# Kernel optimization log

Hardware: AMD Instinct MI355X
Metric: run time of the kernel (lower is better)

The kernel has to match this reference:

```python
"""Hybrid parallel-head-group decoder layer (Hymba-style integration).

One layer = one adaLN-modulated pre-RMSNorm mixer sub-layer. A single combined
input projection feeds two head groups that read the same normalised input:
  A) chunked causal spatial-gating MLP (gMLP SGU, chunks of 128, per-head 128x128
     lower-triangular position-mixing matrices),
  B) DSA-style sparse attention: a lightning indexer (relu scores, per-query head
     weights) selects k = min(256, SEQ/4) causal keys per query, which are gathered
     and attended with GQA + QK-norm + shared T5 relative-position bias.
Each branch is widened Mamba-style with a SiLU gate path. Branch outputs are
RMS-normalised, gated, concatenated over head groups and sent through one output
projection; the residual update is gated by the adaLN gate.

Inputs:  x (BATCH, SEQ, D_MODEL) float32, c (BATCH, D_MODEL) float32, parameters.
Output:  (BATCH, SEQ, D_MODEL) float32.
"""
import math
import jax, jax.numpy as jnp
from jax import lax
import numpy as np

D_MODEL = 4096
BATCH = 4
SEQ = 2048
DEPTH = 1

MIX_WIDTH = D_MODEL
W_A = MIX_WIDTH // 2
W_B = MIX_WIDTH - W_A
CHUNK = 128
A_HEADS = 16
A_HEAD_DIM = W_A // A_HEADS
HEAD_DIM = 128
B_HEADS = W_B // HEAD_DIM
B_KV_HEADS = 4
B_GROUP = B_HEADS // B_KV_HEADS
IDX_HEADS = 32
IDX_DIM = 128
TOPK_MAX = 256
Q_BLOCK = 128
NUM_BUCKETS = 32
MAX_DISTANCE = 128
EPS = 1e-6
NEG = -1e30

IN_SPLITS = (W_A, W_A, W_A,
             W_B, B_KV_HEADS * HEAD_DIM, B_KV_HEADS * HEAD_DIM, W_B,
             IDX_HEADS * IDX_DIM, IDX_DIM, IDX_HEADS)
N_IN = sum(IN_SPLITS)


def rms_norm(x, g):
    xf = x.astype(jnp.float32)
    y = xf * lax.rsqrt(jnp.mean(xf * xf, axis=-1, keepdims=True) + EPS)
    return (y * g.astype(jnp.float32)).astype(x.dtype)


def layer_norm(x, g, b):
    xf = x.astype(jnp.float32)
    mu = jnp.mean(xf, axis=-1, keepdims=True)
    var = jnp.mean(jnp.square(xf - mu), axis=-1, keepdims=True)
    y = (xf - mu) * lax.rsqrt(var + EPS)
    return (y * g.astype(jnp.float32) + b.astype(jnp.float32)).astype(x.dtype)


def t5_bucket(dist):
    """Unidirectional T5 bucket of causal distance dist = t - s >= 0."""
    max_exact = NUM_BUCKETS // 2
    n = jnp.maximum(dist, 0)
    nf = jnp.maximum(n, 1).astype(jnp.float32)
    large = max_exact + (jnp.log(nf / max_exact) / math.log(MAX_DISTANCE / max_exact)
                         * (NUM_BUCKETS - max_exact)).astype(jnp.int32)
    large = jnp.minimum(large, NUM_BUCKETS - 1)
    return jnp.where(n < max_exact, n, large)


def chunked_sgu(u, v, ln_v_g, ln_v_b, w_s, b_s):
    """u, v: (B, S, W_A) -> (B, S, W_A); causal spatial gating within 128-chunks."""
    B, S, _ = u.shape
    u = jax.nn.gelu(u)
    v = layer_norm(jax.nn.gelu(v), ln_v_g, ln_v_b)
    n_chunks = S // CHUNK
    v = v.reshape(B, n_chunks, CHUNK, A_HEADS, A_HEAD_DIM)
    u = u.reshape(B, n_chunks, CHUNK, A_HEADS, A_HEAD_DIM)
    ws = w_s * jnp.tril(jnp.ones((CHUNK, CHUNK), w_s.dtype))[None]
    sp = jnp.einsum('hts,bnshc->bnthc', ws, v) + b_s.T[None, None, :, :, None]
    return (u * sp).reshape(B, S, W_A)


def sparse_attention(q, k, v, q_idx, k_idx, w_idx, rel_bias, k_sel):
    """q (B,S,HB,DH), k/v (B,S,KV,DH), q_idx (B,S,HI,DI), k_idx (B,S,DI), w_idx (B,S,HI)."""
    B, S = q.shape[:2]
    n_blocks = S // Q_BLOCK
    s_pos = jnp.arange(S)
    qg = q.reshape(B, S, B_KV_HEADS, B_GROUP, HEAD_DIM)
    gather = jax.vmap(lambda seq, ids: seq[ids])
    k_idx32 = k_idx.astype(jnp.float32)

    def block(i):
        t0 = i * Q_BLOCK
        qb = lax.dynamic_slice_in_dim(qg, t0, Q_BLOCK, axis=1)
        qib = lax.dynamic_slice_in_dim(q_idx, t0, Q_BLOCK, axis=1)
        wib = lax.dynamic_slice_in_dim(w_idx, t0, Q_BLOCK, axis=1)
        t_pos = t0 + jnp.arange(Q_BLOCK)
        dots = jnp.einsum('bqhd,bsd->bqhs', qib.astype(jnp.float32), k_idx32)
        score = jnp.einsum('bqh,bqhs->bqs', wib.astype(jnp.float32), jax.nn.relu(dots))
        causal = s_pos[None, :] <= t_pos[:, None]
        score = jnp.where(causal[None], score, -jnp.inf)
        _, sel = lax.top_k(score, k_sel)
        valid = sel <= t_pos[None, :, None]
        ks = gather(k, sel)
        vs = gather(v, sel)
        logits = jnp.einsum('bqgrd,bqkgd->bqgrk', qb, ks).astype(jnp.float32) * (HEAD_DIM ** -0.5)
        bias = rel_bias[t5_bucket(t_pos[None, :, None] - sel)].astype(jnp.float32)
        bias = bias.reshape(B, Q_BLOCK, k_sel, B_KV_HEADS, B_GROUP).transpose(0, 1, 3, 4, 2)
        logits = jnp.where(valid[:, :, None, None, :], logits + bias, NEG)
        p = jax.nn.softmax(logits, axis=-1).astype(vs.dtype)
        o = jnp.einsum('bqgrk,bqkgd->bqgrd', p, vs)
        return o.reshape(B, Q_BLOCK, W_B)

    out = lax.map(block, jnp.arange(n_blocks))
    return out.transpose(1, 0, 2, 3).reshape(B, S, W_B)


def hybrid_layer(x, c, w_ada, b_ada, norm_g, w_in, ln_v_g, ln_v_b, w_s, b_s,
                 q_norm_g, k_norm_g, out_norm_a_g, out_norm_b_g, w_out, rel_bias, k_sel):
    B, S, D = x.shape
    mod = jax.nn.silu(c) @ w_ada + b_ada
    shift, scale, gate = jnp.split(mod, 3, axis=-1)
    h = rms_norm(x, norm_g) * (1 + scale[:, None, :]) + shift[:, None, :]
    z = h @ w_in
    offs = np.cumsum(IN_SPLITS)[:-1].tolist()
    uA, vA, gA, qB, kB, vB, gB, qI, kI, wI = jnp.split(z, offs, axis=-1)
    yA = chunked_sgu(uA, vA, ln_v_g, ln_v_b, w_s, b_s)
    q = rms_norm(qB.reshape(B, S, B_HEADS, HEAD_DIM), q_norm_g)
    k = rms_norm(kB.reshape(B, S, B_KV_HEADS, HEAD_DIM), k_norm_g)
    v = vB.reshape(B, S, B_KV_HEADS, HEAD_DIM)
    q_idx = qI.reshape(B, S, IDX_HEADS, IDX_DIM)
    w_idx = wI * (IDX_HEADS ** -0.5 * IDX_DIM ** -0.5)
    yB = sparse_attention(q, k, v, q_idx, kI, w_idx, rel_bias, k_sel)
    yA = rms_norm(yA, out_norm_a_g) * jax.nn.silu(gA)
    yB = rms_norm(yB, out_norm_b_g) * jax.nn.silu(gB)
    y = jnp.concatenate([yA, yB], axis=-1) @ w_out
    return x + gate[:, None, :] * y


def setup_inputs(seed: int = 0) -> dict:
    key = jax.random.key(seed)
    ks = jax.random.split(key, 16)
    f = jnp.float32
    nrm = lambda k, shape: jax.random.normal(k, shape, f)
    return {
        "x": nrm(ks[0], (BATCH, SEQ, D_MODEL)),
        "c": nrm(ks[1], (BATCH, D_MODEL)),
        "w_ada": nrm(ks[2], (DEPTH, D_MODEL, 3 * D_MODEL)) * (0.5 * D_MODEL ** -0.5),
        "b_ada": nrm(ks[3], (DEPTH, 3 * D_MODEL)) * 0.01,
        "norm_g": 1.0 + 0.02 * nrm(ks[4], (DEPTH, D_MODEL)),
        "w_in": nrm(ks[5], (DEPTH, D_MODEL, N_IN)) * D_MODEL ** -0.5,
        "ln_v_g": 1.0 + 0.02 * nrm(ks[6], (DEPTH, W_A)),
        "ln_v_b": 0.02 * nrm(ks[7], (DEPTH, W_A)),
        "w_s": nrm(ks[8], (DEPTH, A_HEADS, CHUNK, CHUNK)) * (0.5 * CHUNK ** -0.5),
        "b_s": 1.0 + 0.1 * nrm(ks[9], (DEPTH, A_HEADS, CHUNK)),
        "q_norm_g": 1.0 + 0.02 * nrm(ks[10], (DEPTH, HEAD_DIM)),
        "k_norm_g": 1.0 + 0.02 * nrm(ks[11], (DEPTH, HEAD_DIM)),
        "rel_bias": 0.5 * nrm(ks[12], (NUM_BUCKETS, B_HEADS)),
        "out_norm_a_g": 1.0 + 0.02 * nrm(ks[13], (DEPTH, W_A)),
        "out_norm_b_g": 1.0 + 0.02 * nrm(ks[14], (DEPTH, W_B)),
        "w_out": nrm(ks[15], (DEPTH, MIX_WIDTH, D_MODEL)) * MIX_WIDTH ** -0.5,
    }


def reference(x, c, w_ada, b_ada, norm_g, w_in, ln_v_g, ln_v_b, w_s, b_s,
              q_norm_g, k_norm_g, rel_bias, out_norm_a_g, out_norm_b_g, w_out):
    k_sel = min(TOPK_MAX, x.shape[1] // 4)
    for l in range(DEPTH):
        x = hybrid_layer(x, c, w_ada[l], b_ada[l], norm_g[l], w_in[l], ln_v_g[l], ln_v_b[l],
                         w_s[l], b_s[l], q_norm_g[l], k_norm_g[l], out_norm_a_g[l],
                         out_norm_b_g[l], w_out[l], rel_bias, k_sel)
    return x
```

## Files before the change

kernel.hip:

```cpp
#include <hip/hip_runtime.h>
#include <hip/hip_cooperative_groups.h>
#include <cstdio>
#include <cstdint>
namespace cg = cooperative_groups;

#define LAS __attribute__((address_space(3)))
typedef _Float16 h8 __attribute__((ext_vector_type(8)));
typedef _Float16 h4 __attribute__((ext_vector_type(4)));
typedef _Float16 h2 __attribute__((ext_vector_type(2)));
typedef float f32x2 __attribute__((ext_vector_type(2)));
typedef float f32x4 __attribute__((ext_vector_type(4)));
typedef float f32x16 __attribute__((ext_vector_type(16)));
typedef unsigned u32x2 __attribute__((ext_vector_type(2)));
typedef unsigned u32x4 __attribute__((ext_vector_type(4)));

constexpr int NB = 4, SEQ = 2048, DM = 4096, NT = NB * SEQ;
constexpr int NZ = 15520, NZP = 15616;
constexpr int C_U = 0, C_V = 2048, C_GA = 4096, C_QB = 6144, C_KB = 8192, C_VB = 8704, C_GB = 9216, C_QI = 11264, C_KI = 15360, C_WI = 15488;
constexpr float EPS = 1e-6f;
constexpr int TOPK = 256;
constexpr int KSPLIT = 16;

constexpr size_t MiB = 1u << 20;
constexpr size_t WS_WTIN = 1 * MiB;
// ... 3 lines not shown
constexpr size_t WS_V = 251 * MiB;
constexpr size_t WS_GA = 283 * MiB;
constexpr size_t WS_QB = 315 * MiB;
constexpr size_t WS_KB = 347 * MiB;
constexpr size_t WS_VV = 355 * MiB;
constexpr size_t WS_GB = 363 * MiB;
constexpr size_t WS_QI = 395 * MiB;
constexpr size_t WS_KI = 459 * MiB;
constexpr size_t WS_WI = 463 * MiB;
constexpr size_t WS_MODP = 464 * MiB;
constexpr size_t WS_MOD = 467 * MiB;
constexpr size_t WS_VSTAT = 468 * MiB;
constexpr size_t WS_MASK = 470 * MiB;
constexpr size_t WS_Y = 472 * MiB;
constexpr size_t WS_SSQA = 536 * MiB;
constexpr size_t WS_SSQB = 537 * MiB;
constexpr size_t WS_KN = 538 * MiB;
constexpr size_t WS_WS16 = 546 * MiB;
constexpr size_t WS_END = 547 * MiB;

constexpr int LDS_BYTES = 147456;
constexpr int LDS_X = 131072;

__device__ __forceinline__ float wave_sum(float v) {
#pragma unroll
    for (int o = 1; o < 64; o <<= 1) v += __shfl_xor(v, o);
    return v;
}
__device__ __forceinline__ float wave_max(float v) {
#pragma unroll
    for (int o = 1; o < 64; o <<= 1) v = fmaxf(v, __shfl_xor(v, o));
    return v;
}
__device__ __forceinline__ unsigned pk_h2(float lo, float hi) { h2 v = {(_Float16)lo, (_Float16)hi}; return __builtin_bit_cast(unsigned, v); }
__device__ __forceinline__ float fast_exp(float x) { return __builtin_amdgcn_exp2f(x * 1.44269504089f); }
__device__ __forceinline__ float gelu_tanh(float x) {
    const float u = 1.5957691216f * (x + 0.044715f * x * x * x);
    return x * __builtin_amdgcn_rcpf(1.0f + fast_exp(-u));
}
__device__ __forceinline__ float relu1(float x) { float r; asm("v_max_f32 %0, 0, %1" : "=v"(r) : "v"(x)); return r; }
__device__ __forceinline__ float silu_f(float x) { return x * __builtin_amdgcn_rcpf(1.0f + fast_exp(-x)); }
__device__ __forceinline__ unsigned cvtpk_bf16(float lo, float hi) { unsigned r; asm volatile("v_cvt_pk_bf16_f32 %0, %1, %2" : "=v"(r) : "v"(lo), "v"(hi)); return r; }

namespace pg8 {
constexpr int BM = 256, BK = 64, HALF = 128, HTB = HALF * BK * 2, STAGE_BYTES = 8 * HTB, NXCD = 8, WGM = 8;
__host__ __device__ __forceinline__ int lds_byte(int r, int c) { const int st = (r >> 4) * 2 + (c >> 5), rr = r & 15, cc = c & 31, ob = rr * 64 + cc * 2; return st * 1024 + (ob ^ (((ob >> 9) & 1) << 5)); }
__host__ __device__ __forceinline__ void stage_rc(int b, int& R, int& C) { const int st = b / 1024, sb = b % 1024, swz = sb ^ (((sb >> 9) & 1) << 5); R = (st >> 1) * 16 + swz / 64; C = (st & 1) * 32 + (swz % 64) / 2; }
__host__ __device__ __forceinline__ int perm32(int rho) { const int n = rho >> 4, i = rho & 15; return 8 * (i >> 2) + 4 * n + (i & 3); }
struct Unit { int pm, pn; };
struct Gemm { const _Float16* A; const _Float16* Bt; int M, N, K; };
struct StaticOrder {
    int nM, nN, nwg, G, c;
    __host__ __device__ void init(int M, int N, int G_, int c_) { nM = M / BM; nN = N / BM; nwg = nM * nN; G = G_; c = c_; }
    __host__ __device__ bool next(int i, Unit& u) const {
        const long L = (long)i * G + c; if (L >= nwg) return false;
        int wgid = (int)L; { const int q = nwg / NXCD, r = nwg % NXCD, xcd = wgid % NXCD, off = wgid / NXCD; wgid = (xcd < r ? xcd * (q + 1) : r * (q + 1) + (xcd - r) * q) + off; }
        const int nig = WGM * nN, gid = wgid / nig, fm = gid * WGM, gsz = (nM - fm) < WGM ? (nM - fm) : WGM;
        u.pm = fm + ((wgid % nig) % gsz); u.pn = (wgid % nig) / gsz; return true;
    }
};

template <class Epi, bool ALIGN_EPI = true, bool SP2 = true>
__device__ __forceinline__ void gemm_phase(LAS unsigned char* lds, const Gemm g, const StaticOrder& S, const Epi& E) {
    const int tid = threadIdx.x, wid = __builtin_amdgcn_readfirstlane(tid >> 6), lane = tid & 63, wr = wid >> 2, wc = wid & 3, fr = lane & 15, fq = lane >> 4;
    const int K = g.K, nt = K / BK;
    unsigned voffA[2], voffB[2];
#pragma unroll
    for (int i = 0; i < 2; ++i) { int R, C; stage_rc(tid * 16 + i * 8192, R, C); const int Rb = Epi::PERM ? ((R & ~31) + perm32(R & 31)) : R;
        voffA[i] = (unsigned)(R * K + C) * 2u; voffB[i] = (unsigned)(Rb * K + C) * 2u; }
    const size_t kstep = (size_t)(BK * 2);
    const size_t hstep = (size_t)HALF * K * 2;
    const size_t tstep = 2 * hstep;
    const unsigned ldsw = (unsigned)wid * 1024u;
    const int aoff = lds_byte(wr * 64 + fr, fq * 8), boff = lds_byte(wc * 32 + fr, fq * 8);
#define PG8_SA(b, h) (((b) * 2 + (h)) * HTB)
#define PG8_SB(b, h) ((4 + (b) * 2 + (h)) * HTB)
#define PG8_STAGE(bufoff, gbase, voff) do { _Pragma("unroll") for (int _i = 0; _i < 2; ++_i) \
        __builtin_amdgcn_global_load_lds((const unsigned*)((const char*)(gbase) + (voff)[_i]), (LAS unsigned*)(lds + (bufoff) + ldsw + _i * 8192), 16, 0, 0); } while (0)
#define PG8_LDA(dst, b, h) do { _Pragma("unroll") for (int m = 0; m < 4; ++m) _Pragma("unroll") for (int k = 0; k < 2; ++k) dst[m][k] = *(const LAS h8*)(lds + PG8_SA(b, h) + aoff + m * 2048 + k * 1024); } while (0)
#define PG8_LDB(dst, b, h) do { _Pragma("unroll") for (int n = 0; n < 2; ++n) _Pragma("unroll") for (int k = 0; k < 2; ++k) dst[n][k] = *(const LAS h8*)(lds + PG8_SB(b, h) + boff + n * 2048 + k * 1024); } while (0)
#define PG8_MMA(ai, bj, At, Bt) do { __builtin_amdgcn_s_setprio(1); _Pragma("unroll") for (int m = 0; m < 4; ++m) _Pragma("unroll") for (int n = 0; n < 2; ++n) _Pragma("unroll") for (int k = 0; k < 2; ++k) \
        acc[ai][bj][m][n] = __builtin_amdgcn_mfma_f32_16x16x32_f16(Bt[n][k], At[m][k], acc[ai][bj][m][n], 0, 0, 0); __builtin_amdgcn_s_setprio(0); } while (0)
#define PG8_WAIT_V(n) asm volatile("s_waitcnt vmcnt(" #n ")" ::: "memory")
#define PG8_WAIT_L(n) asm volatile("s_waitcnt lgkmcnt(" #n ")" ::: "memory")
#define PG8_BAR __builtin_amdgcn_s_barrier()
#define PG8_SCHED __builtin_amdgcn_sched_barrier(0)
    Unit cur, nxt; int ui = 0;
    if (!S.next(0, cur)) return;
    f32x4 acc[2][2][4][2];
#pragma unroll
    for (int a = 0; a < 2; ++a)
#pragma unroll
        for (int b = 0; b < 2; ++b)
#pragma unroll
            for (int m = 0; m < 4; ++m)
#pragma unroll
                for (int n = 0; n < 2; ++n) acc[a][b][m][n] = (f32x4){0.f, 0.f, 0.f, 0.f};
    h8 At[4][2], B0[2][2], B1[2][2];
    const char* cA = (const char*)g.A + (size_t)cur.pm * tstep; const char* cB = (const char*)g.Bt + (size_t)cur.pn * tstep;
    if constexpr (Epi::HAS_MID) E.begin(cur, ui, lds);
    if constexpr (SP2) {
        PG8_STAGE(PG8_SB(0, 0), cB, voffB); PG8_STAGE(PG8_SB(0, 1), cB + hstep, voffB); PG8_STAGE(PG8_SA(0, 0), cA, voffA); PG8_STAGE(PG8_SA(0, 1), cA + hstep, voffA);
        if (wr == 1) PG8_BAR;
        PG8_WAIT_V(2); PG8_BAR;
        PG8_STAGE(PG8_SB(1, 0), cB + kstep, voffB); PG8_STAGE(PG8_SA(1, 0), cA + kstep, voffA); PG8_STAGE(PG8_SB(1, 1), cB + hstep + kstep, voffB);
        PG8_WAIT_V(6); PG8_BAR;
    } else {
        PG8_STAGE(PG8_SB(0, 0), cB, voffB); PG8_STAGE(PG8_SA(0, 0), cA, voffA); PG8_STAGE(PG8_SB(0, 1), cB + hstep, voffB); PG8_STAGE(PG8_SA(0, 1), cA + hstep, voffA);
        if (wr == 1) PG8_BAR;
        PG8_WAIT_V(4); PG8_BAR;
        PG8_STAGE(PG8_SB(1, 0), cB + kstep, voffB); PG8_STAGE(PG8_SA(1, 0), cA + kstep, voffA); PG8_STAGE(PG8_SB(1, 1), cB + hstep + kstep, voffB);
        PG8_WAIT_V(6); PG8_BAR;
    }
    for (;;) {
        const bool has_next = S.next(ui + 1, nxt);
// ... 130 lines not shown
                    } else if (bj == 0) {
                        *(u32x4*)(dst + (size_t)row * 128 + cl) = w;
                    } else if (wc == 0) {
                        float* wp = WI + (size_t)row * 32 + 8 * fq;
                        *(f32x4*)wp = (f32x4){v[0], v[1], v[2], v[3]} * 0.015625f;
                        *(f32x4*)(wp + 4) = (f32x4){v[4], v[5], v[6], v[7]} * 0.015625f;
                    }
                }
                if (stats) {
                    s1 += __shfl_xor(s1, 16); s1 += __shfl_xor(s1, 32);
                    s2 += __shfl_xor(s2, 16); s2 += __shfl_xor(s2, 32);
                    if (fq == 0) VSTAT[(size_t)row * 32 + (pn - 8) * 4 + wc] = (f32x2){s1, s2};
                }
            }
    }
};

struct EpiOut {
    static constexpr bool PERM = false, HAS_MID = true, HAS_AFTER = false;
    const float* x; float* out; const float* mod; const float* ssqa; const float* ssqb;
    __device__ __forceinline__ void begin(const pg8::Unit& u, int ui, LAS unsigned char* lds) const {
        const int tid = threadIdx.x;
        if (tid < 256) {
            const int row = u.pm * 256 + tid;
            const f32x4* pa = (const f32x4*)(ssqa + (size_t)row * 16);
            f32x4 a0 = pa[0], a1 = pa[1], a2 = pa[2], a3 = pa[3];
            const f32x4* pb = (const f32x4*)(ssqb + (size_t)row * 16);
            f32x4 b0 = pb[0], b1 = pb[1], b2 = pb[2], b3 = pb[3];
            b0 = (b0 + b1) + (b2 + b3);
            a0 = (a0 + a1) + (a2 + a3);
            const float sa = (a0[0] + a0[1]) + (a0[2] + a0[3]), sb = (b0[0] + b0[1]) + (b0[2] + b0[3]);
            const float ra = 1.0f / sqrtf(sa * (1.0f / 2048.0f) + EPS), rb = 1.0f / sqrtf(sb * (1.0f / 2048.0f) + EPS);
            LAS f32x2* F = (LAS f32x2*)(lds + LDS_X) + (ui & 1) * 256;
            F[tid] = (f32x2){ra / rb, rb};
        }
    }
    __device__ __forceinline__ void mid(f32x4 (&acc)[2][2][4][2], int ui, int wr, int fr, LAS unsigned char* lds) const {
        const LAS f32x2* F = (const LAS f32x2*)(lds + LDS_X) + (ui & 1) * 256;
#pragma unroll
        for (int ai = 0; ai < 2; ++ai)
#pragma unroll
            for (int m = 0; m < 4; ++m) {
                const float r = F[ai * 128 + wr * 64 + m * 16 + fr].x;
#pragma unroll
                for (int bj = 0; bj < 2; ++bj)
#pragma unroll
                    for (int n = 0; n < 2; ++n) acc[ai][bj][m][n] = acc[ai][bj][m][n] * r;
            }
    }
    __device__ __forceinline__ void operator()(const f32x4 (&acc)[2][2][4][2], const pg8::Unit& u, int ui, int wr, int wc, int fr, int fq, LAS unsigned char* lds) const {
        const LAS f32x2* F = (const LAS f32x2*)(lds + LDS_X) + (ui & 1) * 256;
        const int b = u.pm >> 3;
        const int col0 = u.pn * 256 + wc * 32 + 4 * fq;
        f32x4 gv[2][2];
#pragma unroll
        for (int bj = 0; bj < 2; ++bj)
#pragma unroll
            for (int n = 0; n < 2; ++n) gv[bj][n] = *(const f32x4*)(mod + (size_t)b * 3 * DM + 2 * DM + col0 + bj * 128 + n * 16);
        f32x4 xa[2][2], xb[2][2];
#define EPO_LOAD(dst, g_) do { const int rl_ = ((g_) >> 2) * 128 + wr * 64 + ((g_) & 3) * 16 + fr; const size_t off_ = (size_t)(u.pm * 256 + rl_) * DM + col0; \
        _Pragma("unroll") for (int bj = 0; bj < 2; ++bj) _Pragma("unroll") for (int n = 0; n < 2; ++n) dst[bj][n] = *(const f32x4*)(x + off_ + bj * 128 + n * 16); } while (0)
#define EPO_STORE(src, g_) do { const int rl_ = ((g_) >> 2) * 128 + wr * 64 + ((g_) & 3) * 16 + fr; const size_t off_ = (size_t)(u.pm * 256 + rl_) * DM + col0; const float rb_ = F[rl_].y; \
        _Pragma("unroll") for (int bj = 0; bj < 2; ++bj) _Pragma("unroll") for (int n = 0; n < 2; ++n) \
            __builtin_nontemporal_store(src[bj][n] + gv[bj][n] * (acc[(g_) >> 2][bj][(g_) & 3][n] * rb_), (f32x4*)(out + off_ + bj * 128 + n * 16)); } while (0)
        EPO_LOAD(xa, 0);
        EPO_LOAD(xb, 1); EPO_STORE(xa, 0); asm volatile("" ::: "memory");
        EPO_LOAD(xa, 2); EPO_STORE(xb, 1); asm volatile("" ::: "memory");
        EPO_LOAD(xb, 3); EPO_STORE(xa, 2); asm volatile("" ::: "memory");
        EPO_LOAD(xa, 4); EPO_STORE(xb, 3); asm volatile("" ::: "memory");
        EPO_LOAD(xb, 5); EPO_STORE(xa, 4); asm volatile("" ::: "memory");
        EPO_LOAD(xa, 6); EPO_STORE(xb, 5); asm volatile("" ::: "memory");
        EPO_LOAD(xb, 7); EPO_STORE(xa, 6); asm volatile("" ::: "memory");
        EPO_STORE(xb, 7);
#undef EPO_LOAD
#undef EPO_STORE
    }
};


namespace att {
typedef short bf16x8 __attribute__((ext_vector_type(8)));
typedef short s16x4 __attribute__((ext_vector_type(4)));
#define ATT_KSWZ(row, colB) ((row) * 256 + ((colB) ^ (((row) & 7) << 4)))
// ... 149 lines not shown
            if (__popcll(__ballot(key >= cand)) >= r) T = cand;
        }
        exact = (cnt_hi + __popcll(__ballot(key >= T)) == TOPK);
    }
    asm volatile("" : "+v"(T));
    if (exact) {
#pragma unroll
        for (int i = 0; i < 32; ++i) {
            const unsigned long long m = __ballot(uk[i] >= T);
            if (lane == 0) *(u32x2*)(mrow + 2 * i) = (u32x2){(unsigned)m, (unsigned)(m >> 32)};
        }
    } else {
        int cgt = 0;
#pragma unroll
        for (int i = 0; i < 32; ++i) cgt += __popcll(__ballot(uk[i] > T));
        int need = TOPK - cgt;
#pragma unroll 1
        for (int i = 0; i < 32; ++i) {
            unsigned ui = 0u;
#pragma unroll
            for (int q = 0; q < 32; ++q) ui = (q == i) ? uk[q] : ui;
            const unsigned long long gt = __ballot(ui > T);
            unsigned long long eq = __ballot(ui == T);
            int ce = __popcll(eq);
            while (ce > need) { eq &= ~(1ull << (63 - __clzll(eq))); --ce; }
            need -= ce;
            const unsigned long long m = gt | eq;
            if (lane == 0) *(u32x2*)(mrow + 2 * i) = (u32x2){(unsigned)m, (unsigned)(m >> 32)};
        }
    }
}

struct GmlpPar { const float* ln_v_g; const float* ln_v_b; const float* b_s; const float* out_norm_a_g; };
__device__ __forceinline__ void gmlp_unit(int un, const _Float16* UBl, const _Float16* VBl, const _Float16* GABl, const _Float16* WS16, const f32x2* VSTAT, _Float16* Y, float* SSQA,
                                          const GmlpPar a, LAS unsigned char* lds, int tid, int lane, int wave) {
    LAS _Float16* vnT = (LAS _Float16*)lds;
    LAS float* sp = (LAS float*)(lds + 34816);
    LAS float* mu = (LAS float*)(lds + 34816 + 67584);
    const int r32 = lane & 31, hi = lane >> 5, tb = wave >> 1, chalf = wave & 1;
    const int hh = un & 15, nchk = (un >> 4) & 15, b = un >> 8;
    const int tok0 = b * SEQ + nchk * 128, c0 = hh * 128;
    const size_t tile = (size_t)((b * 16 + nchk) * 16 + hh) * 16384;
    const int tq = tid >> 5, cq = tid & 31;
    const int stt = tid >> 2, spart = tid & 3;
    f32x2 stv[8];
    { const f32x2* vp = VSTAT + (size_t)(tok0 + stt) * 32 + spart * 8;
#pragma unroll
      for (int q = 0; q < 8; ++q) stv[q] = vp[q]; }
    const int vcc = (tid & 15) * 8;
    h8 gvv[4];
#pragma unroll
    for (int p = 0; p < 4; ++p) gvv[p] = __builtin_nontemporal_load((const h8*)(VBl + tile + ((p * 512 + tid) >> 4) * 128 + vcc));
    const f32x4 lg0 = *(const f32x4*)(a.ln_v_g + c0 + vcc), lg1 = *(const f32x4*)(a.ln_v_g + c0 + vcc + 4);
    const f32x4 lb0 = *(const f32x4*)(a.ln_v_b + c0 + vcc), lb1 = *(const f32x4*)(a.ln_v_b + c0 + vcc + 4);
    h8 wfr[8];
    { const _Float16* wp = WS16 + ((size_t)hh * 128 + 32 * tb + r32) * 128 + 8 * hi;
#pragma unroll
      for (int kk = 0; kk < 8; ++kk) wfr[kk] = (kk <= 2 * tb + 1) ? *(const h8*)(wp + 16 * kk) : (h8){0, 0, 0, 0, 0, 0, 0, 0}; }
    h4 gu[8], gg[8]; float bsv[8];
#pragma unroll
    for (int i = 0; i < 8; ++i) { const int tt = tq * 8 + i; gu[i] = __builtin_nontemporal_load((const h4*)(UBl + tile + tt * 128 + 4 * cq)); gg[i] = __builtin_nontemporal_load((const h4*)(GABl + tile + tt * 128 + 4 * cq)); bsv[i] = a.b_s[hh * 128 + tt]; }
    const f32x4 og = *(const f32x4*)(a.out_norm_a_g + c0 + 4 * cq);
    __syncthreads();
    {
        float s1 = 0.f, s2 = 0.f;
#pragma unroll
        for (int q = 0; q < 8; ++q) { s1 += stv[q].x; s2 += stv[q].y; }
// ... 13 lines not shown
        }
    }
    __syncthreads();
    {
        f32x16 acc0, acc1;
#pragma unroll
        for (int r = 0; r < 16; ++r) { acc0[r] = 0.f; acc1[r] = 0.f; }
        const LAS _Float16* bp = vnT + (chalf * 64 + r32) * 136 + 8 * hi;
#pragma unroll
        for (int kk = 0; kk < 8; ++kk) {
            if (kk <= 2 * tb + 1) {
                const h8 b0 = *(const LAS h8*)(bp + 16 * kk), b1 = *(const LAS h8*)(bp + 32 * 136 + 16 * kk);
                acc0 = __builtin_amdgcn_mfma_f32_32x32x16_f16(wfr[kk], b0, acc0, 0, 0, 0);
                acc1 = __builtin_amdgcn_mfma_f32_32x32x16_f16(wfr[kk], b1, acc1, 0, 0, 0);
            }
        }
#pragma unroll
        for (int r = 0; r < 16; ++r) {
            const int tt = 32 * tb + (r & 3) + 8 * (r >> 2) + 4 * hi;
            sp[tt * 132 + chalf * 64 + r32] = acc0[r]; sp[tt * 132 + chalf * 64 + 32 + r32] = acc1[r];
        }
    }
    __syncthreads();
#pragma unroll
    for (int i = 0; i < 8; ++i) {
        const int tt = tq * 8 + i; const size_t row = (size_t)(tok0 + tt);
        const f32x4 spv = *(const LAS f32x4*)(sp + tt * 132 + 4 * cq);
        f32x4 y; float ss = 0.f;
#pragma unroll
        for (int q = 0; q < 4; ++q) { y[q] = (float)gu[i][q] * (spv[q] + bsv[i]); ss += y[q] * y[q]; y[q] = y[q] * og[q] * (float)gg[i][q]; }
#pragma unroll
        for (int o = 1; o < 32; o <<= 1) ss += __shfl_xor(ss, o);
        if (cq == 0) SSQA[row * 16 + hh] = ss;
        u32x2 w; w.x = pk_h2(y[0], y[1]); w.y = pk_h2(y[2], y[3]);
        *(u32x2*)(Y + row * DM + c0 + 4 * cq) = w;
    }
}

struct Args {
    const float* x; const float* c; const float* w_ada; const float* b_ada; const float* norm_g; const float* w_in; const float* ln_v_g; const float* ln_v_b;
    const float* w_s; const float* b_s; const float* q_norm_g; const float* k_norm_g; const float* rel_bias; const float* out_norm_a_g; const float* out_norm_b_g; const float* w_out;
    float* out; unsigned char* ws; int ph_lo, ph_hi;
};

__device__ __forceinline__ void p0_transpose_item(const float* W, int K, int N, _Float16* WT, LAS float* scr, int kb, int nb, int lane) {
    const int k0 = 64 * kb, n0 = 32 * nb;
    const int c = lane & 7;
    if (n0 >= N) {
#pragma unroll
        for (int j = 0; j < 4; ++j) { const int n = (lane >> 3) + 8 * j; *(u32x4*)(WT + (size_t)(n0 + n) * K + k0 + 8 * c) = (u32x4){0u, 0u, 0u, 0u}; }
        return;
    }
#pragma unroll 8
    for (int i = 0; i < 32; ++i) { const int kk = 2 * i + (lane >> 5); scr[kk * 33 + (lane & 31)] = __builtin_nontemporal_load(W + (size_t)(k0 + kk) * N + n0 + (lane & 31)); }
    asm volatile("s_waitcnt lgkmcnt(0)" ::: "memory");
#pragma unroll
    for (int j = 0; j < 4; ++j) { const int n = (lane >> 3) + 8 * j; const LAS float* s = scr + (8 * c) * 33 + n;
        u32x4 o; o.x = pk_h2(s[0 * 33], s[1 * 33]); o.y = pk_h2(s[2 * 33], s[3 * 33]); o.z = pk_h2(s[4 * 33], s[5 * 33]); o.w = pk_h2(s[6 * 33], s[7 * 33]);
        *(u32x4*)(WT + (size_t)(n0 + n) * K + k0 + 8 * c) = o; }
    asm volatile("s_waitcnt lgkmcnt(0)" ::: "memory");
}

__global__ void __launch_bounds__(512, 2) fwd_kernel(Args a) {
    extern __shared__ __attribute__((aligned(16))) unsigned char lds_raw[];
    LAS unsigned char* lds = (LAS unsigned char*)lds_raw;
    cg::grid_group grid = cg::this_grid();
    const int tid = threadIdx.x, lane = tid & 63, wave = __builtin_amdgcn_readfirstlane(tid >> 6);
    const int G = gridDim.x, blk = blockIdx.x;
    const int gw = blk * 8 + wave, NGW = G * 8;
    unsigned char* ws = a.ws;
    _Float16* WTin = (_Float16*)(ws + WS_WTIN); _Float16* WTout = (_Float16*)(ws + WS_WTOUT);
    _Float16* H = (_Float16*)(ws + WS_H); _Float16* Y = (_Float16*)(ws + WS_Y);
    const _Float16* UBl = (const _Float16*)(ws + WS_U); const _Float16* VBl = (const _Float16*)(ws + WS_V); const _Float16* GABl = (const _Float16*)(ws + WS_GA);
    const _Float16* QBm = (const _Float16*)(ws + WS_QB); const _Float16* KBm = (const _Float16*)(ws + WS_KB); const _Float16* VVm = (const _Float16*)(ws + WS_VV);
    const _Float16* GBm = (const _Float16*)(ws + WS_GB); const _Float16* QIm = (const _Float16*)(ws + WS_QI); const _Float16* KIm = (const _Float16*)(ws + WS_KI);
    float* WI = (float*)(ws + WS_WI); float* MODP = (float*)(ws + WS_MODP); float* MOD = (float*)(ws + WS_MOD);
    f32x2* VSTAT = (f32x2*)(ws + WS_VSTAT); unsigned* MASK = (unsigned*)(ws + WS_MASK);
    float* SSQA = (float*)(ws + WS_SSQA); float* SSQB = (float*)(ws + WS_SSQB);
    const int lo = a.ph_lo, hi = a.ph_hi;
    const int gmlp_pre = (G == 256) ? 768 : 0;
#ifndef PHMASK
#define PHMASK 63
#endif
#define IN(k) (((PHMASK >> (k)) & 1) && lo <= (k) && (k) < hi)
    volatile LAS unsigned* xbw = (volatile LAS unsigned*)(lds + LDS_X + 8192);
    if (tid < 4) xbw[tid] = 0u;
    __syncthreads();
    const XcdBarrier xbar = xcd_barrier_post((unsigned*)ws, xbw);
    if (a.ph_lo < 0) grid.sync();
#define SEAM(k) do { if (IN(k) && IN((k) + 1)) xcd_barrier(xbar); } while (0)

    if (IN(0)) {
        LAS float* sc = (LAS float*)lds;
        for (int i = tid; i < NB * DM; i += 512) sc[i] = silu_f(a.c[i]);
        __syncthreads();
        LAS float* scr = (LAS float*)(lds + 65536 + wave * 8704);
        constexpr int N_ADA = 96 * KSPLIT;
        constexpr int N_TIN = 64 * (NZP / 32), N_TOUT = 64 * (DM / 32), N_WS = 16 * 128;
        for (int it = gw; it < N_ADA + N_TIN + N_TOUT + N_WS; it += NGW) {
            if (it < N_ADA) {
                const int jb = it % 96, ks = it / 96, j0 = jb * 128 + 2 * lane, k0 = ks * (DM / KSPLIT);
                f32x2 acc[NB];
#pragma unroll
                for (int b = 0; b < NB; ++b) acc[b] = (f32x2){0.f, 0.f};
                const float* wp = a.w_ada + (size_t)k0 * (3 * DM) + j0;
#pragma unroll 8
                for (int k = 0; k < DM / KSPLIT; ++k) {
                    const f32x2 w = __builtin_nontemporal_load((const f32x2*)(wp + (size_t)k * (3 * DM)));
#pragma unroll
                    for (int b = 0; b < NB; ++b) acc[b] += w * sc[b * DM + k0 + k];
                }
#pragma unroll
                for (int b = 0; b < NB; ++b) *(f32x2*)(MODP + ((size_t)ks * NB + b) * (3 * DM) + j0) = acc[b];
            } else if (it < N_ADA + N_TIN) {
                const int r = it - N_ADA; p0_transpose_item(a.w_in, DM, NZ, WTin, scr, r / (NZP / 32), r % (NZP / 32), lane);
            } else if (it < N_ADA + N_TIN + N_TOUT) {
                const int r = it - N_ADA - N_TIN; p0_transpose_item(a.w_out, DM, DM, WTout, scr, r / (DM / 32), r % (DM / 32), lane);
            } else {
                const int r = it - N_ADA - N_TIN - N_TOUT, tt = r & 127;
                const f32x2 w = *(const f32x2*)(a.w_s + (size_t)r * 128 + 2 * lane);
                *(unsigned*)((_Float16*)(ws + WS_WS16) + (size_t)r * 128 + 2 * lane) = pk_h2(2 * lane <= tt ? w.x : 0.f, 2 * lane + 1 <= tt ? w.y : 0.f);
            }
        }
    }
    SEAM(0);

    if (IN(1)) {
        {
            const int per = (NB * 3 * DM) / G;
            for (int i = tid; i < per; i += 512) {
                const int e = blk * per + i, b = e / (3 * DM), j = e % (3 * DM);
                float s = a.b_ada[j];
                for (int ks = 0; ks < KSPLIT; ++ks) s += MODP[((size_t)ks * NB + b) * (3 * DM) + j];
                MOD[e] = s;
            }
        }
        const int rows_per = NT / G;
        const int b = (blk * rows_per) / SEQ;
        LAS float* sh = (LAS float*)lds;
#pragma unroll 1
        for (int j4 = tid; j4 < 2 * DM / 4; j4 += 512) {
            f32x4 pv[KSPLIT];
#pragma unroll
            for (int ks = 0; ks < KSPLIT; ++ks) pv[ks] = *(const f32x4*)(MODP + ((size_t)ks * NB + b) * (3 * DM) + 4 * j4);
            f32x4 s4 = *(const f32x4*)(a.b_ada + 4 * j4);
#pragma unroll
            for (int ks = 0; ks < KSPLIT; ++ks) s4 += pv[ks];
            if (4 * j4 >= DM) s4 = (s4 + 1.0f) * *(const f32x4*)(a.norm_g + 4 * j4 - DM);
            *(LAS f32x4*)(sh + 4 * j4) = s4;
        }
// ... 282 lines not shown
                    ATT_PK4(p0, 0, pa0); ATT_PK4(p0, 8, pa1); ATT_PK4(p1, 0, pa2); ATT_PK4(p1, 8, pa3); \
                    ATT_SBAR(); \
                    const int vb = vb0 + (BF) * 16384; \
                    pv_one<0>(o[0], vb, pa0, pa1, pa2, pa3); pv_one<1>(o[1], vb, pa0, pa1, pa2, pa3); pv_one<2>(o[2], vb, pa0, pa1, pa2, pa3); pv_one<3>(o[3], vb, pa0, pa1, pa2, pa3); \
                    __syncthreads(); \
                } while (0)
                {
                    int j = 0;
#pragma unroll 1
                    for (; j + 1 < NTL; j += 2) { ATT_TILE(0, j); ATT_TILE(1, j + 1); }
                    if (j < NTL) ATT_TILE(0, j);
                }
#undef ATT_TILE
                int t_e = 64 * qb + 32 * qh, r32_e = r32, hi_e = hi; asm volatile("" : "+v"(t_e), "+v"(r32_e), "+v"(hi_e));
                lsum += __shfl_xor(lsum, 32);
                if (hi_e == 0) li_l[r32_e] = lsum;
                asm volatile("s_waitcnt lgkmcnt(0)" ::: "memory");
                LAS _Float16* ot = (LAS _Float16*)(lds + L_V) + wave * 4096;
#pragma unroll
                for (int r = 0; r < 16; ++r) {
                    const int qrow = crow(r, hi_e);
                    const float rl = __builtin_amdgcn_rcpf(li_l[qrow]);
                    float ssq = 0.f;
#pragma unroll
                    for (int d0 = 0; d0 < 4; ++d0) { const float ov = o[d0][r] * rl; ssq += ov * ov; ot[qrow * 128 + 32 * d0 + r32_e] = (_Float16)ov; }
#pragma unroll
                    for (int of = 1; of < 32; of <<= 1) ssq += __shfl_xor(ssq, of);
                    if (r32_e == 0) SSQB[((size_t)b * SEQ + t_e + qrow) * 16 + h] = ssq;
                }
                asm volatile("s_waitcnt lgkmcnt(0)" ::: "memory");
                {
                    int lane_e = lane; asm volatile("" : "+v"(lane_e));
                    const int c16 = lane_e & 15, qs = lane_e >> 4;
                    const f32x4 og0 = *(const f32x4*)(a.out_norm_b_g + h * 128 + 8 * c16), og1 = *(const f32x4*)(a.out_norm_b_g + h * 128 + 8 * c16 + 4);
#pragma unroll
                    for (int hf = 0; hf < 2; ++hf) {
                    h8 gbv[4], ovv[4];
#pragma unroll
                    for (int i = 0; i < 4; ++i) {
                        const int q = qs + 4 * (4 * hf + i); const size_t tk = (size_t)b * SEQ + t_e + q;
                        gbv[i] = __builtin_nontemporal_load((const h8*)(GBm + tk * 2048 + h * 128 + 8 * c16));
                        ovv[i] = *(const LAS h8*)(ot + q * 128 + 8 * c16);
                    }
#pragma unroll
                    for (int i = 0; i < 4; ++i) {
                        const int q = qs + 4 * (4 * hf + i); const size_t tk = (size_t)b * SEQ + t_e + q;
                        u32x4 w;
                        w.x = pk_h2((float)ovv[i][0] * og0[0] * (float)gbv[i][0], (float)ovv[i][1] * og0[1] * (float)gbv[i][1]);
                        w.y = pk_h2((float)ovv[i][2] * og0[2] * (float)gbv[i][2], (float)ovv[i][3] * og0[3] * (float)gbv[i][3]);
                        w.z = pk_h2((float)ovv[i][4] * og1[0] * (float)gbv[i][4], (float)ovv[i][5] * og1[1] * (float)gbv[i][5]);
                        w.w = pk_h2((float)ovv[i][6] * og1[2] * (float)gbv[i][6], (float)ovv[i][7] * og1[3] * (float)gbv[i][7]);
                        *(u32x4*)(Y + tk * DM + 2048 + h * 128 + 8 * c16) = w;
                    }
                    asm volatile("" ::: "memory");
                    }
                }
#undef ATT_DMA
#undef ATT_PK4
            }
        }
    }
    SEAM(4);

    if (IN(5)) {
        pg8::Gemm g{Y, WTout, NT, DM, DM}; pg8::StaticOrder S; S.init(NT, DM, G, blk);
        EpiOut E{a.x, a.out, MOD, SSQA, SSQB};
        pg8::gemm_phase<EpiOut>(lds, g, S, E);
    }
#undef IN
#undef SEAM
}

extern "C" void kernel_launch(void* const* d_in, const int* in_sizes, int n_in, void* d_out, int out_size, void* d_ws, size_t ws_size, hipStream_t stream) {
    static int grid = 0;
    if (grid == 0) {
        if (n_in != 16 || out_size != NT * DM || ws_size < WS_END) { fprintf(stderr, "kernel_launch: unexpected shapes (n_in %d out %d ws %zu)\n", n_in, out_size, ws_size); grid = -1; return; }
        int dev = 0, cus = 0, per_cu = 0;
        hipGetDevice(&dev);
        hipDeviceGetAttribute(&cus, hipDeviceAttributeMultiprocessorCount, dev);
        hipFuncSetAttribute((const void*)fwd_kernel, hipFuncAttributeMaxDynamicSharedMemorySize, LDS_BYTES);
        hipOccupancyMaxActiveBlocksPerMultiprocessor(&per_cu, (const void*)fwd_kernel, 512, LDS_BYTES);
        if (per_cu < 1) { fprintf(stderr, "kernel_launch: occupancy query says %d blocks per CU\n", per_cu); grid = -1; return; }
        grid = cus;
        if (grid > 256) grid = 256;
        (void)hipGetLastError();
    }
    if (grid < 0) return;
    Args a{};
    a.x = (const float*)d_in[0]; a.c = (const float*)d_in[1]; a.w_ada = (const float*)d_in[2]; a.b_ada = (const float*)d_in[3]; a.norm_g = (const float*)d_in[4];
    a.w_in = (const float*)d_in[5]; a.ln_v_g = (const float*)d_in[6]; a.ln_v_b = (const float*)d_in[7]; a.w_s = (const float*)d_in[8]; a.b_s = (const float*)d_in[9];
    a.q_norm_g = (const float*)d_in[10]; a.k_norm_g = (const float*)d_in[11]; a.rel_bias = (const float*)d_in[12]; a.out_norm_a_g = (const float*)d_in[13];
    a.out_norm_b_g = (const float*)d_in[14]; a.w_out = (const float*)d_in[15];
    a.out = (float*)d_out; a.ws = (unsigned char*)d_ws; a.ph_lo = 0; a.ph_hi = 6;
    (void)hipMemsetAsync(d_ws, 0, XCD_BAR_WORDS * 4 + 256, stream);
    void* args[] = {&a};
    hipError_t e = hipLaunchCooperativeKernel((const void*)fwd_kernel, dim3(grid), dim3(512), args, LDS_BYTES, stream);
    if (e != hipSuccess) fprintf(stderr, "kernel_launch: cooperative launch failed: %s (grid %d)\n", hipGetErrorString(e), grid);
}
```

Baseline: 1.558 ms.

## Run output projection GEMM in FP8 with scaled activations and weights

Converts the output-projection weights to FP8 (scaled by 256) during the transpose prologue. Both branch outputs written to Y are now scaled per group and stored as FP8 instead of FP16. The final GEMM uses the MFMA f8f6f4 16x16x128 scaled instruction, and the epilogue factors are adjusted to undo the scales. This halves operand bytes and raises matrix throughput for the largest GEMM, at the cost of reduced numerical accuracy and the risk of clamping outliers at ±448.

```diff
diff --git a/kernel.hip b/kernel.hip
--- a/kernel.hip
+++ b/kernel.hip
@@ -59,6 +59,10 @@
     for (int o = 1; o < 64; o <<= 1) v = fmaxf(v, __shfl_xor(v, o));
     return v;
 }
+constexpr float Y8_SA = 8.f, Y8_SB = 32.f, W8_S = 256.f;
+__device__ __forceinline__ float clamp448(float v) { return __builtin_amdgcn_fmed3f(v, -448.f, 448.f); }
+__device__ __forceinline__ unsigned pk_fp8x4(float a, float b, float c, float d) {
+    int r = __builtin_amdgcn_cvt_pk_fp8_f32(clamp448(a), clamp448(b), 0, false); r = __builtin_amdgcn_cvt_pk_fp8_f32(clamp448(c), clamp448(d), r, true); return (unsigned)r; }
 __device__ __forceinline__ unsigned pk_h2(float lo, float hi) { h2 v = {(_Float16)lo, (_Float16)hi}; return __builtin_bit_cast(unsigned, v); }
 __device__ __forceinline__ float fast_exp(float x) { return __builtin_amdgcn_exp2f(x * 1.44269504089f); }
 __device__ __forceinline__ float gelu_tanh(float x) {
@@ -74,8 +78,10 @@
 __host__ __device__ __forceinline__ int lds_byte(int r, int c) { const int st = (r >> 4) * 2 + (c >> 5), rr = r & 15, cc = c & 31, ob = rr * 64 + cc * 2; return st * 1024 + (ob ^ (((ob >> 9) & 1) << 5)); }
 __host__ __device__ __forceinline__ void stage_rc(int b, int& R, int& C) { const int st = b / 1024, sb = b % 1024, swz = sb ^ (((sb >> 9) & 1) << 5); R = (st >> 1) * 16 + swz / 64; C = (st & 1) * 32 + (swz % 64) / 2; }
 __host__ __device__ __forceinline__ int perm32(int rho) { const int n = rho >> 4, i = rho & 15; return 8 * (i >> 2) + 4 * n + (i & 3); }
+typedef int i32x8 __attribute__((ext_vector_type(8)));
+__device__ __forceinline__ i32x8 pg8_cat(h8 lo, h8 hi) { const u32x4 a = __builtin_bit_cast(u32x4, lo), b = __builtin_bit_cast(u32x4, hi); return (i32x8){(int)a.x, (int)a.y, (int)a.z, (int)a.w, (int)b.x, (int)b.y, (int)b.z, (int)b.w}; }
 struct Unit { int pm, pn; };
-struct Gemm { const _Float16* A; const _Float16* Bt; int M, N, K; };
+struct Gemm { const void* A; const void* Bt; int M, N, K; };
 struct StaticOrder {
     int nM, nN, nwg, G, c;
     __host__ __device__ void init(int M, int N, int G_, int c_) { nM = M / BM; nN = N / BM; nwg = nM * nN; G = G_; c = c_; }
@@ -87,27 +93,31 @@
     }
 };
 
-template <class Epi, bool ALIGN_EPI = true, bool SP2 = true>
+template <class Epi, bool ALIGN_EPI = true, bool SP2 = true, bool FP8 = false>
 __device__ __forceinline__ void gemm_phase(LAS unsigned char* lds, const Gemm g, const StaticOrder& S, const Epi& E) {
     const int tid = threadIdx.x, wid = __builtin_amdgcn_readfirstlane(tid >> 6), lane = tid & 63, wr = wid >> 2, wc = wid & 3, fr = lane & 15, fq = lane >> 4;
-    const int K = g.K, nt = K / BK;
+    const int K = g.K, RB = FP8 ? K : 2 * K  , nt = RB / 128;
     unsigned voffA[2], voffB[2];
 #pragma unroll
     for (int i = 0; i < 2; ++i) { int R, C; stage_rc(tid * 16 + i * 8192, R, C); const int Rb = Epi::PERM ? ((R & ~31) + perm32(R & 31)) : R;
-        voffA[i] = (unsigned)(R * K + C) * 2u; voffB[i] = (unsigned)(Rb * K + C) * 2u; }
+        voffA[i] = (unsigned)(R * RB + 2 * C); voffB[i] = (unsigned)(Rb * RB + 2 * C); }
     const size_t kstep = (size_t)(BK * 2);
-    const size_t hstep = (size_t)HALF * K * 2;
+    const size_t hstep = (size_t)HALF * RB;
     const size_t tstep = 2 * hstep;
     const unsigned ldsw = (unsigned)wid * 1024u;
     const int aoff = lds_byte(wr * 64 + fr, fq * 8), boff = lds_byte(wc * 32 + fr, fq * 8);
 #define PG8_SA(b, h) (((b) * 2 + (h)) * HTB)
 #define PG8_SB(b, h) ((4 + (b) * 2 + (h)) * HTB)
-#define PG8_STAGE(bufoff, gbase, voff) do { _Pragma("unroll") for (int _i = 0; _i < 2; ++_i) \
-        __builtin_amdgcn_global_load_lds((const unsigned*)((const char*)(gbase) + (voff)[_i]), (LAS unsigned*)(lds + (bufoff) + ldsw + _i * 8192), 16, 0, 0); } while (0)
+#define PG8_STAGE(bufoff, gbase, voff) do { _Pragma("unroll") for (int _i = 0; _i < 2; ++_i) { unsigned _v = (voff)[_i]; if constexpr (FP8) asm volatile("" : "+v"(_v)); \
+        __builtin_amdgcn_global_load_lds((const unsigned*)((const char*)(gbase) + _v), (LAS unsigned*)(lds + (bufoff) + ldsw + _i * 8192), 16, 0, 0); } } while (0)
 #define PG8_LDA(dst, b, h) do { _Pragma("unroll") for (int m = 0; m < 4; ++m) _Pragma("unroll") for (int k = 0; k < 2; ++k) dst[m][k] = *(const LAS h8*)(lds + PG8_SA(b, h) + aoff + m * 2048 + k * 1024); } while (0)
 #define PG8_LDB(dst, b, h) do { _Pragma("unroll") for (int n = 0; n < 2; ++n) _Pragma("unroll") for (int k = 0; k < 2; ++k) dst[n][k] = *(const LAS h8*)(lds + PG8_SB(b, h) + boff + n * 2048 + k * 1024); } while (0)
-#define PG8_MMA(ai, bj, At, Bt) do { __builtin_amdgcn_s_setprio(1); _Pragma("unroll") for (int m = 0; m < 4; ++m) _Pragma("unroll") for (int n = 0; n < 2; ++n) _Pragma("unroll") for (int k = 0; k < 2; ++k) \
-        acc[ai][bj][m][n] = __builtin_amdgcn_mfma_f32_16x16x32_f16(Bt[n][k], At[m][k], acc[ai][bj][m][n], 0, 0, 0); __builtin_amdgcn_s_setprio(0); } while (0)
+#define PG8_MMA(ai, bj, At, Bt) do { __builtin_amdgcn_s_setprio(1); \
+        if constexpr (FP8) { _Pragma("unroll") for (int m = 0; m < 4; ++m) _Pragma("unroll") for (int n = 0; n < 2; ++n) \
+            acc[ai][bj][m][n] = __builtin_amdgcn_mfma_scale_f32_16x16x128_f8f6f4(pg8_cat(Bt[n][0], Bt[n][1]), pg8_cat(At[m][0], At[m][1]), acc[ai][bj][m][n], 0, 0, 0, 0x7F7F7F7F, 0, 0x7F7F7F7F); } \
+        else { _Pragma("unroll") for (int m = 0; m < 4; ++m) _Pragma("unroll") for (int n = 0; n < 2; ++n) _Pragma("unroll") for (int k = 0; k < 2; ++k) \
+            acc[ai][bj][m][n] = __builtin_amdgcn_mfma_f32_16x16x32_f16(Bt[n][k], At[m][k], acc[ai][bj][m][n], 0, 0, 0); } \
+        __builtin_amdgcn_s_setprio(0); } while (0)
 #define PG8_WAIT_V(n) asm volatile("s_waitcnt vmcnt(" #n ")" ::: "memory")
 #define PG8_WAIT_L(n) asm volatile("s_waitcnt lgkmcnt(" #n ")" ::: "memory")
 #define PG8_BAR __builtin_amdgcn_s_barrier()
@@ -304,10 +314,11 @@
             const float sa = (a0[0] + a0[1]) + (a0[2] + a0[3]), sb = (b0[0] + b0[1]) + (b0[2] + b0[3]);
             const float ra = 1.0f / sqrtf(sa * (1.0f / 2048.0f) + EPS), rb = 1.0f / sqrtf(sb * (1.0f / 2048.0f) + EPS);
             LAS f32x2* F = (LAS f32x2*)(lds + LDS_X) + (ui & 1) * 256;
-            F[tid] = (f32x2){ra / rb, rb};
+            F[tid] = (f32x2){(ra * Y8_SB) / (rb * Y8_SA), rb * (1.0f / (Y8_SB * W8_S))};
         }
     }
     __device__ __forceinline__ void mid(f32x4 (&acc)[2][2][4][2], int ui, int wr, int fr, LAS unsigned char* lds) const {
+        asm volatile("" : "+v"(fr));
         const LAS f32x2* F = (const LAS f32x2*)(lds + LDS_X) + (ui & 1) * 256;
 #pragma unroll
         for (int ai = 0; ai < 2; ++ai)
@@ -321,6 +332,7 @@
             }
     }
     __device__ __forceinline__ void operator()(const f32x4 (&acc)[2][2][4][2], const pg8::Unit& u, int ui, int wr, int wc, int fr, int fq, LAS unsigned char* lds) const {
+        asm volatile("" : "+v"(fr), "+v"(fq));
         const LAS f32x2* F = (const LAS f32x2*)(lds + LDS_X) + (ui & 1) * 256;
         const int b = u.pm >> 3;
         const int col0 = u.pn * 256 + wc * 32 + 4 * fq;
@@ -536,7 +548,7 @@
 }
 
 struct GmlpPar { const float* ln_v_g; const float* ln_v_b; const float* b_s; const float* out_norm_a_g; };
-__device__ __forceinline__ void gmlp_unit(int un, const _Float16* UBl, const _Float16* VBl, const _Float16* GABl, const _Float16* WS16, const f32x2* VSTAT, _Float16* Y, float* SSQA,
+__device__ __forceinline__ void gmlp_unit(int un, const _Float16* UBl, const _Float16* VBl, const _Float16* GABl, const _Float16* WS16, const f32x2* VSTAT, unsigned char* Y, float* SSQA,
                                           const GmlpPar a, LAS unsigned char* lds, int tid, int lane, int wave) {
     LAS _Float16* vnT = (LAS _Float16*)lds;
     LAS float* sp = (LAS float*)(lds + 34816);
@@ -616,8 +628,7 @@
 #pragma unroll
         for (int o = 1; o < 32; o <<= 1) ss += __shfl_xor(ss, o);
         if (cq == 0) SSQA[row * 16 + hh] = ss;
-        u32x2 w; w.x = pk_h2(y[0], y[1]); w.y = pk_h2(y[2], y[3]);
-        *(u32x2*)(Y + row * DM + c0 + 4 * cq) = w;
+        *(unsigned*)(Y + row * DM + c0 + 4 * cq) = pk_fp8x4(y[0] * Y8_SA, y[1] * Y8_SA, y[2] * Y8_SA, y[3] * Y8_SA);
     }
 }
 
@@ -642,6 +653,18 @@
     for (int j = 0; j < 4; ++j) { const int n = (lane >> 3) + 8 * j; const LAS float* s = scr + (8 * c) * 33 + n;
         u32x4 o; o.x = pk_h2(s[0 * 33], s[1 * 33]); o.y = pk_h2(s[2 * 33], s[3 * 33]); o.z = pk_h2(s[4 * 33], s[5 * 33]); o.w = pk_h2(s[6 * 33], s[7 * 33]);
         *(u32x4*)(WT + (size_t)(n0 + n) * K + k0 + 8 * c) = o; }
+    asm volatile("s_waitcnt lgkmcnt(0)" ::: "memory");
+}
+__device__ __forceinline__ void p0_transpose_item_f8(const float* W, int K, int N, unsigned char* WT, LAS float* scr, int kb, int nb, int lane) {
+    const int k0 = 64 * kb, n0 = 32 * nb;
+    const int c = lane & 7;
+#pragma unroll 8
+    for (int i = 0; i < 32; ++i) { const int kk = 2 * i + (lane >> 5); scr[kk * 33 + (lane & 31)] = __builtin_nontemporal_load(W + (size_t)(k0 + kk) * N + n0 + (lane & 31)); }
+    asm volatile("s_waitcnt lgkmcnt(0)" ::: "memory");
+#pragma unroll
+    for (int j = 0; j < 4; ++j) { const int n = (lane >> 3) + 8 * j; const LAS float* s = scr + (8 * c) * 33 + n;
+        u32x2 o; o.x = pk_fp8x4(s[0 * 33] * W8_S, s[1 * 33] * W8_S, s[2 * 33] * W8_S, s[3 * 33] * W8_S); o.y = pk_fp8x4(s[4 * 33] * W8_S, s[5 * 33] * W8_S, s[6 * 33] * W8_S, s[7 * 33] * W8_S);
+        *(u32x2*)(WT + (size_t)(n0 + n) * K + k0 + 8 * c) = o; }
     asm volatile("s_waitcnt lgkmcnt(0)" ::: "memory");
 }
 
@@ -653,8 +676,8 @@
     const int G = gridDim.x, blk = blockIdx.x;
     const int gw = blk * 8 + wave, NGW = G * 8;
     unsigned char* ws = a.ws;
-    _Float16* WTin = (_Float16*)(ws + WS_WTIN); _Float16* WTout = (_Float16*)(ws + WS_WTOUT);
-    _Float16* H = (_Float16*)(ws + WS_H); _Float16* Y = (_Float16*)(ws + WS_Y);
+    _Float16* WTin = (_Float16*)(ws + WS_WTIN); unsigned char* WTout = ws + WS_WTOUT;
+    _Float16* H = (_Float16*)(ws + WS_H); unsigned char* Y = ws + WS_Y;
     const _Float16* UBl = (const _Float16*)(ws + WS_U); const _Float16* VBl = (const _Float16*)(ws + WS_V); const _Float16* GABl = (const _Float16*)(ws + WS_GA);
     const _Float16* QBm = (const _Float16*)(ws + WS_QB); const _Float16* KBm = (const _Float16*)(ws + WS_KB); const _Float16* VVm = (const _Float16*)(ws + WS_VV);
     const _Float16* GBm = (const _Float16*)(ws + WS_GB); const _Float16* QIm = (const _Float16*)(ws + WS_QI); const _Float16* KIm = (const _Float16*)(ws + WS_KI);
@@ -699,7 +722,7 @@
             } else if (it < N_ADA + N_TIN) {
                 const int r = it - N_ADA; p0_transpose_item(a.w_in, DM, NZ, WTin, scr, r / (NZP / 32), r % (NZP / 32), lane);
             } else if (it < N_ADA + N_TIN + N_TOUT) {
-                const int r = it - N_ADA - N_TIN; p0_transpose_item(a.w_out, DM, DM, WTout, scr, r / (DM / 32), r % (DM / 32), lane);
+                const int r = it - N_ADA - N_TIN; p0_transpose_item_f8(a.w_out, DM, DM, WTout, scr, r / (DM / 32), r % (DM / 32), lane);
             } else {
                 const int r = it - N_ADA - N_TIN - N_TOUT, tt = r & 127;
                 const f32x2 w = *(const f32x2*)(a.w_s + (size_t)r * 128 + 2 * lane);
@@ -1048,7 +1071,7 @@
                 {
                     int lane_e = lane; asm volatile("" : "+v"(lane_e));
                     const int c16 = lane_e & 15, qs = lane_e >> 4;
-                    const f32x4 og0 = *(const f32x4*)(a.out_norm_b_g + h * 128 + 8 * c16), og1 = *(const f32x4*)(a.out_norm_b_g + h * 128 + 8 * c16 + 4);
+                    const f32x4 og0 = *(const f32x4*)(a.out_norm_b_g + h * 128 + 8 * c16) * Y8_SB, og1 = *(const f32x4*)(a.out_norm_b_g + h * 128 + 8 * c16 + 4) * Y8_SB;
 #pragma unroll
                     for (int hf = 0; hf < 2; ++hf) {
                     h8 gbv[4], ovv[4];
@@ -1061,12 +1084,10 @@
 #pragma unroll
                     for (int i = 0; i < 4; ++i) {
                         const int q = qs + 4 * (4 * hf + i); const size_t tk = (size_t)b * SEQ + t_e + q;
-                        u32x4 w;
-                        w.x = pk_h2((float)ovv[i][0] * og0[0] * (float)gbv[i][0], (float)ovv[i][1] * og0[1] * (float)gbv[i][1]);
-                        w.y = pk_h2((float)ovv[i][2] * og0[2] * (float)gbv[i][2], (float)ovv[i][3] * og0[3] * (float)gbv[i][3]);
-                        w.z = pk_h2((float)ovv[i][4] * og1[0] * (float)gbv[i][4], (float)ovv[i][5] * og1[1] * (float)gbv[i][5]);
-                        w.w = pk_h2((float)ovv[i][6] * og1[2] * (float)gbv[i][6], (float)ovv[i][7] * og1[3] * (float)gbv[i][7]);
-                        *(u32x4*)(Y + tk * DM + 2048 + h * 128 + 8 * c16) = w;
+                        u32x2 w;
+                        w.x = pk_fp8x4((float)ovv[i][0] * og0[0] * (float)gbv[i][0], (float)ovv[i][1] * og0[1] * (float)gbv[i][1], (float)ovv[i][2] * og0[2] * (float)gbv[i][2], (float)ovv[i][3] * og0[3] * (float)gbv[i][3]);
+                        w.y = pk_fp8x4((float)ovv[i][4] * og1[0] * (float)gbv[i][4], (float)ovv[i][5] * og1[1] * (float)gbv[i][5], (float)ovv[i][6] * og1[2] * (float)gbv[i][6], (float)ovv[i][7] * og1[3] * (float)gbv[i][7]);
+                        *(u32x2*)(Y + tk * DM + 2048 + h * 128 + 8 * c16) = w;
                     }
                     asm volatile("" ::: "memory");
                     }
@@ -1081,7 +1102,7 @@
     if (IN(5)) {
         pg8::Gemm g{Y, WTout, NT, DM, DM}; pg8::StaticOrder S; S.init(NT, DM, G, blk);
         EpiOut E{a.x, a.out, MOD, SSQA, SSQB};
-        pg8::gemm_phase<EpiOut>(lds, g, S, E);
+        pg8::gemm_phase<EpiOut, true, true, true>(lds, g, S, E);
     }
 #undef IN
 #undef SEAM
```

New measurement: 1.468 ms. -5.8%, faster.
